# Performance work log

Hardware: AMD Instinct MI355X
Metric: run time of the kernel (lower is better)

The kernel has to match this reference:

```python
import math
import jax, jax.numpy as jnp
from jax import lax

D_MODEL = 1024
BATCH = 16
SEQ = 256
DEPTH = 2
DEC_BATCH = 4
DEC_SEQ = 2048
PAST_LEN = 512

GRID_W = 64
EPS = 1e-6
N_MOD = 6
CHUNK = 128
A_GROUPS = 4
A_GROUP_W = 128
A_WIDTH = A_GROUPS * A_GROUP_W
LRU_BLOCKS = 8
LRU_BLOCK_W = 64
LRU_WIDTH = LRU_BLOCKS * LRU_BLOCK_W
CONV_W = 4
LRU_C = 8.0
ATT_HEADS = 4
ATT_HD = 64
ATT_VD = 2 * ATT_HD
ATT_WIDTH = ATT_HEADS * ATT_VD
Q_BLOCK = 128
ROPE_BASE = 10000.0
ROPE_AXIS_DIM = ATT_HD // 2
ROPE_FREQS = ROPE_AXIS_DIM // 2
N_BRANCH = 3
IN_SPLITS = (A_WIDTH, 2 * A_WIDTH, 2 * A_WIDTH + LRU_WIDTH, 2 * A_WIDTH + 2 * LRU_WIDTH,
             2 * A_WIDTH + 2 * LRU_WIDTH + ATT_WIDTH, 2 * A_WIDTH + 2 * LRU_WIDTH + 2 * ATT_WIDTH,
             2 * A_WIDTH + 2 * LRU_WIDTH + 3 * ATT_WIDTH)
IN_WIDTH = IN_SPLITS[-1] + N_BRANCH * D_MODEL
PEER_HEADS = 8
N_KEYS = 128
N_EXPERTS = N_KEYS * N_KEYS
PEER_QDIM = 256
PEER_HALF = PEER_QDIM // 2
PEER_TOPK = 16
TOKEN_BLOCK = 128


def rmsnorm(x, gain):
    xf = x.astype(jnp.float32)
    y = xf * lax.rsqrt(jnp.mean(xf * xf, axis=-1, keepdims=True) + EPS)
    return (y * gain.astype(jnp.float32)).astype(x.dtype)


def axial_rope_tables(rows):
    row_ids = jnp.repeat(jnp.arange(rows), GRID_W).astype(jnp.float32)
    col_ids = jnp.tile(jnp.arange(GRID_W), rows).astype(jnp.float32)
    inv_freq = ROPE_BASE ** (-jnp.arange(ROPE_FREQS, dtype=jnp.float32) / ROPE_FREQS)
    ang_r = (row_ids[:, None] * inv_freq)[:, None, None, :]
    ang_c = (col_ids[:, None] * inv_freq)[:, None, None, :]
    return (jnp.cos(ang_r), jnp.sin(ang_r), jnp.cos(ang_c), jnp.sin(ang_c))


def rotate(x, cos, sin):
    x1, x2 = x[..., :ROPE_FREQS], x[..., ROPE_FREQS:]
    return jnp.concatenate([x1 * cos - x2 * sin, x1 * sin + x2 * cos], axis=-1)


def apply_axial_rope(x, tabs):
    cos_r, sin_r, cos_c, sin_c = tabs
    xf = x.astype(jnp.float32)
    out = jnp.concatenate([rotate(xf[..., :ROPE_AXIS_DIM], cos_r, sin_r),
                           rotate(xf[..., ROPE_AXIS_DIM:], cos_c, sin_c)], axis=-1)
    return out.astype(x.dtype)


def chunk_mlp(u, v, g_v, w_s, b_s):
    b, s, _ = u.shape
    vn = rmsnorm(v, g_v).reshape(b, s // CHUNK, CHUNK, A_GROUPS, A_GROUP_W)
    mixed = jnp.einsum('gpq,bnqgc->bnpgc', w_s, vn) + b_s.T[None, None, :, :, None]
    return u * mixed.reshape(b, s, A_WIDTH)


def centred_conv(x, w, bias):
    s = x.shape[1]
    left = CONV_W // 2
    xp = jnp.pad(x, ((0, 0), (left, CONV_W - 1 - left), (0, 0)))
    return sum(xp[:, j:j + s] * w[j] for j in range(CONV_W)) + bias


def blockdiag(x, w):
    xb = x.reshape(x.shape[:-1] + (LRU_BLOCKS, LRU_BLOCK_W))
    return jnp.einsum('bshi,hij->bshj', xb, w).reshape(x.shape)


def linear_scan(a, bx, h0):
    def combine(left, right):
        a_l, b_l = left
        a_r, b_r = right
        return a_l * a_r, a_r * b_l + b_r
    a_cum, b_cum = lax.associative_scan(combine, (a, bx), axis=1)
    return a_cum * h0[:, None, :] + b_cum


def lru_direction(xc, p, d, h0):
    xf = xc.astype(jnp.float32)
    r = jax.nn.sigmoid(blockdiag(xf, p['lru_w_r'][d]) + p['lru_b_r'][d])
    i = jax.nn.sigmoid(blockdiag(xf, p['lru_w_i'][d]) + p['lru_b_i'][d])
    log_a = -LRU_C * r * jax.nn.softplus(-p['lru_lam'][d].astype(jnp.float32))
    bx = jnp.sqrt(-jnp.expm1(2.0 * log_a)) * (i * xf)
    hs = linear_scan(jnp.exp(log_a), bx, h0.astype(jnp.float32))
    return hs, hs[:, -1]


def diff_attention(q, k, v, lam):
    b, sq, h = q.shape[0], q.shape[1], q.shape[2]
    nb = sq // Q_BLOCK
    qb = q.reshape(b, nb, Q_BLOCK, h, 2, ATT_HD).transpose(1, 0, 2, 3, 4, 5)
    scale = ATT_HD ** -0.5

    def one_block(qblk):
        s = jnp.einsum('bqhtd,bkhtd->bhtqk', qblk, k).astype(jnp.float32) * scale
        prob = jax.nn.softmax(s, axis=-1)
        w = prob[:, :, 0] - lam * prob[:, :, 1]
        return jnp.einsum('bhqk,bkhd->bqhd', w.astype(v.dtype), v)

    out = lax.map(one_block, qb)
    return out.transpose(1, 0, 2, 3, 4).reshape(b, sq, h, ATT_VD)


def peer(h, wq, sub_keys, u_tab, v_tab):
    b, s, d = h.shape
    blocks = h.reshape(-1, TOKEN_BLOCK, d)

    def one_block(xb):
        q = (xb @ wq).reshape(TOKEN_BLOCK, PEER_HEADS, 2, PEER_HALF)
        s1 = jnp.einsum('thd,kd->thk', q[:, :, 0], sub_keys[0]).astype(jnp.float32)
        s2 = jnp.einsum('thd,kd->thk', q[:, :, 1], sub_keys[1]).astype(jnp.float32)
        v1, i1 = lax.top_k(s1, PEER_TOPK)
        v2, i2 = lax.top_k(s2, PEER_TOPK)
        n_cand = PEER_TOPK * PEER_TOPK
        cand_s = (v1[..., :, None] + v2[..., None, :]).reshape(TOKEN_BLOCK, PEER_HEADS, n_cand)
        cand_i = (i1[..., :, None] * N_KEYS + i2[..., None, :]).reshape(TOKEN_BLOCK, PEER_HEADS, n_cand)
        top_s, pos = lax.top_k(cand_s, PEER_TOPK)
        idx = jnp.take_along_axis(cand_i, pos, axis=-1)
        gate = jax.nn.softmax(top_s, axis=-1)
        u_e = jnp.take(u_tab, idx, axis=0)
        act = jax.nn.gelu(jnp.einsum('thkd,td->thk', u_e, xb).astype(jnp.float32))
        v_e = jnp.take(v_tab, idx, axis=0)
        return jnp.einsum('thk,thkd->td', (gate * act).astype(v_tab.dtype), v_e)

    out = lax.map(one_block, blocks)
    return out.reshape(b, s, d).astype(h.dtype)


def trunk_layer(x, cond, p, lam_init, rope, lru_h0, ctx_kv):
    b, s, _ = x.shape
    mod = (jax.nn.silu(cond) @ p['w_mod'] + p['b_mod'])[:, None, :]
    sh1, sc1, g1, sh2, sc2, g2 = jnp.split(mod, N_MOD, axis=-1)
    h = rmsnorm(x, p['norm1']) * (1.0 + sc1) + sh1
    a_u, a_v, r_x, r_g, q, k, v, br = jnp.split(h @ p['w_in'], IN_SPLITS, axis=-1)
    y_a = chunk_mlp(a_u, a_v, p['a_norm'], p['a_ws'], p['a_bs'])
    xc = centred_conv(r_x, p['lru_conv_w'], p['lru_conv_b'])
    if lru_h0 is None:
        zero = jnp.zeros((b, LRU_WIDTH), jnp.float32)
        lru_h0 = (zero, zero)
    hs_f, h_f = lru_direction(xc, p, 0, lru_h0[0])
    hs_b, h_b = lru_direction(jnp.flip(xc, axis=1), p, 1, lru_h0[1])
    y_b = (hs_f + jnp.flip(hs_b, axis=1)).astype(x.dtype) * jax.nn.gelu(r_g)
    q = q.reshape(b, s, ATT_HEADS, 2, ATT_HD)
    k = k.reshape(b, s, ATT_HEADS, 2, ATT_HD)
    v = v.reshape(b, s, ATT_HEADS, ATT_VD)
    ctx_state = (k.reshape(b, s, ATT_HEADS, ATT_VD), v, jnp.stack([h_f, h_b], axis=1))
    if rope is not None:
        q = apply_axial_rope(q, rope)
        k = apply_axial_rope(k, rope)
    if ctx_kv is not None:
        k_ctx, v_ctx = ctx_kv
        k = jnp.concatenate([k, k_ctx.reshape(b, -1, ATT_HEADS, 2, ATT_HD).astype(k.dtype)], axis=1)
        v = jnp.concatenate([v, v_ctx.astype(v.dtype)], axis=1)
    lp = p['att_lam']
    lam = jnp.exp(jnp.sum(lp[0] * lp[1])) - jnp.exp(jnp.sum(lp[2] * lp[3])) + lam_init
    o = diff_attention(q, k, v, lam)
    y_c = (rmsnorm(o, p['att_subln']) * (1.0 - lam_init)).reshape(b, s, ATT_WIDTH)
    g_a, g_b, g_c = jnp.split(jax.nn.sigmoid(br), N_BRANCH, axis=-1)
    merged = g_a * (y_a @ p['w_up_a']) + g_b * (y_b @ p['w_up_b']) + g_c * (y_c @ p['w_up_c'])
    x = x + g1 * (merged @ p['w_out'])
    h2 = rmsnorm(x, p['norm2']) * (1.0 + sc2) + sh2
    x = x + g2 * peer(h2, p['peer_wq'], p['peer_keys'], p['peer_u'], p['peer_v'])
    return x, ctx_state


def setup_inputs(seed: int = 0) -> dict:
    key = jax.random.key(seed)
    keys = jax.random.split(key, 40)
    f32 = jnp.float32

    def nrm(i, shape, scale):
        return jax.random.normal(keys[i], shape, f32) * scale

    a0 = jax.random.uniform(keys[13], (DEPTH, 2, LRU_WIDTH), f32, 0.9, 0.999)
    return {
        'x_prompt': nrm(0, (BATCH, SEQ, D_MODEL), 1.0),
        'x_sample': nrm(1, (DEC_BATCH, DEC_SEQ, D_MODEL), 1.0),
        'cache_k': nrm(2, (DEC_BATCH, DEPTH, PAST_LEN, ATT_HEADS, ATT_VD), 1.0),
        'cache_v': nrm(3, (DEC_BATCH, DEPTH, PAST_LEN, ATT_HEADS, ATT_VD), 1.0),
        'state_lru': nrm(4, (DEC_BATCH, DEPTH, 2, LRU_WIDTH), 0.5),
        'c': nrm(5, (DEC_BATCH, D_MODEL), 1.0),
        'c_ctx': nrm(6, (D_MODEL,), 1.0),
        'w_mod': nrm(7, (DEPTH, D_MODEL, N_MOD * D_MODEL), 0.5 * D_MODEL ** -0.5),
        'b_mod': nrm(8, (DEPTH, N_MOD * D_MODEL), 0.02),
        'norm1': 1.0 + nrm(9, (DEPTH, D_MODEL), 0.02),
        'norm2': 1.0 + nrm(10, (DEPTH, D_MODEL), 0.02),
        'w_in': nrm(11, (DEPTH, D_MODEL, IN_WIDTH), D_MODEL ** -0.5),
        'a_norm': 1.0 + nrm(12, (DEPTH, A_WIDTH), 0.02),
        'a_ws': nrm(14, (DEPTH, A_GROUPS, CHUNK, CHUNK), CHUNK ** -0.5),
        'a_bs': 1.0 + nrm(15, (DEPTH, A_GROUPS, CHUNK), 0.02),
        'lru_conv_w': nrm(16, (DEPTH, CONV_W, LRU_WIDTH), CONV_W ** -0.5),
        'lru_conv_b': nrm(17, (DEPTH, LRU_WIDTH), 0.02),
        'lru_w_r': nrm(18, (DEPTH, 2, LRU_BLOCKS, LRU_BLOCK_W, LRU_BLOCK_W), LRU_BLOCK_W ** -0.5),
        'lru_b_r': nrm(19, (DEPTH, 2, LRU_WIDTH), 0.1),
        'lru_w_i': nrm(20, (DEPTH, 2, LRU_BLOCKS, LRU_BLOCK_W, LRU_BLOCK_W), LRU_BLOCK_W ** -0.5),
        'lru_b_i': nrm(21, (DEPTH, 2, LRU_WIDTH), 0.1),
        'lru_lam': jnp.log(a0) - jnp.log1p(-a0),
        'att_lam': nrm(22, (DEPTH, 4, ATT_HD), 0.1),
        'att_subln': 1.0 + nrm(23, (DEPTH, ATT_VD), 0.02),
        'w_up_a': nrm(24, (DEPTH, A_WIDTH, D_MODEL), A_WIDTH ** -0.5),
        'w_up_b': nrm(25, (DEPTH, LRU_WIDTH, D_MODEL), LRU_WIDTH ** -0.5),
        'w_up_c': nrm(26, (DEPTH, ATT_WIDTH, D_MODEL), ATT_WIDTH ** -0.5),
        'w_out': nrm(27, (DEPTH, D_MODEL, D_MODEL), D_MODEL ** -0.5),
        'peer_wq': nrm(28, (DEPTH, D_MODEL, PEER_HEADS * PEER_QDIM), D_MODEL ** -0.5),
        'peer_keys': nrm(29, (DEPTH, 2, N_KEYS, PEER_HALF), PEER_HALF ** -0.5),
        'peer_u': nrm(30, (DEPTH, N_EXPERTS, D_MODEL), D_MODEL ** -0.5),
        'peer_v': nrm(31, (DEPTH, N_EXPERTS, D_MODEL), 0.25),
        'final_norm': 1.0 + nrm(32, (D_MODEL,), 0.02),
    }
# ... rest of the reference not shown
```

## Files before the change

kernel.hip:

```cpp
#include <hip/hip_runtime.h>
#include <hip/hip_cooperative_groups.h>
#include <cstdio>
#include <cstdint>
#include <cstring>
namespace cg = cooperative_groups;

typedef unsigned short u16;
typedef __attribute__((ext_vector_type(8))) short bf16x8;
typedef __attribute__((ext_vector_type(16))) float f32x16;

constexpr int T_CTX = 4096, T_ALL = 12288, DM = 1024, INW = 6656;
constexpr int OUT_YS = 4194304, OUT_K = 12582912, OUT_V = 16777216, OUT_LRU = 20971520;
constexpr int SMEM_BYTES = 75776;
constexpr int NPHASE = 20;

struct Params {
  const float* in[33];
  float* out;
  u16 *WtIn, *WtUpA, *WtUpB, *WtUpC, *WtOut, *WtQ, *KeysB, *AwsB, *LruWt, *PU, *PV;
  float *mod, *rope, *lam, *x;
  u16 *h, *proj, *hs, *ya, *yc, *Qb, *Kb, *Vt;
  int* pidx;
  float* pgate;
  u16* yb;
// ... 167 lines not shown
  for (int i = 0; i < 2; i++) {
    const int c0 = CONTIG ? lane * 16 + i * 8 : i * 512 + lane * 8;
    float4 a = *(const float4*)(xr + c0);
    float4 b = *(const float4*)(xr + c0 + 4);
    xv[i * 8 + 0] = a.x; xv[i * 8 + 1] = a.y; xv[i * 8 + 2] = a.z; xv[i * 8 + 3] = a.w;
    xv[i * 8 + 4] = b.x; xv[i * 8 + 5] = b.y; xv[i * 8 + 6] = b.z; xv[i * 8 + 7] = b.w;
  }
}

__device__ void tr_tile(const float* __restrict__ src, int R, int C, u16* __restrict__ dst, int tr, int tc, float* sT) {
  const int tid = get_tid();
  const int r0 = tr * 64, c0 = tc * 64;
  __syncthreads();
#pragma unroll
  for (int i = 0; i < 4; i++) {
    int r = (tid >> 4) + 16 * i, c4 = (tid & 15) * 4;
    float4 v = *(const float4*)(src + (size_t)(r0 + r) * C + c0 + c4);
    sT[r * 65 + c4 + 0] = v.x; sT[r * 65 + c4 + 1] = v.y; sT[r * 65 + c4 + 2] = v.z; sT[r * 65 + c4 + 3] = v.w;
  }
  __syncthreads();
  const int c = tid >> 2, rq = (tid & 3) * 16;
  uint32_t w[8];
#pragma unroll
  for (int j = 0; j < 8; j++) w[j] = pack2(sT[(rq + 2 * j) * 65 + c], sT[(rq + 2 * j + 1) * 65 + c]);
  u16* d = dst + (size_t)tr * C * 64 + (size_t)(c0 + c) * 64 + rq;
  *(uint4*)(d) = make_uint4(w[0], w[1], w[2], w[3]);
  *(uint4*)(d + 8) = make_uint4(w[4], w[5], w[6], w[7]);
}
__device__ __forceinline__ void cvt_item(const float* __restrict__ src, u16* __restrict__ dst, size_t item) {
  size_t o = item * 2048 + (size_t)get_tid() * 8;
  float4 a = *(const float4*)(src + o), b = *(const float4*)(src + o + 4);
  *(uint4*)(dst + o) = make_uint4(pack2(a.x, a.y), pack2(a.z, a.w), pack2(b.x, b.y), pack2(b.z, b.w));
}

typedef float f32x2 __attribute__((ext_vector_type(2)));
__device__ __forceinline__ void cvt8_item(const float* __restrict__ src, unsigned char* __restrict__ dst, size_t item, float scale) {
  const size_t o = item * 8192 + (size_t)get_tid() * 8;
  float4 a[4], b[4];
#pragma unroll
  for (int q = 0; q < 4; q++) { a[q] = *(const float4*)(src + o + q * 2048); b[q] = *(const float4*)(src + o + q * 2048 + 4); }
#pragma unroll
  for (int q = 0; q < 4; q++) {
    int w0 = __builtin_amdgcn_cvt_pk_fp8_f32(a[q].x * scale, a[q].y * scale, 0, false);
    w0 = __builtin_amdgcn_cvt_pk_fp8_f32(a[q].z * scale, a[q].w * scale, w0, true);
    int w1 = __builtin_amdgcn_cvt_pk_fp8_f32(b[q].x * scale, b[q].y * scale, 0, false);
    w1 = __builtin_amdgcn_cvt_pk_fp8_f32(b[q].z * scale, b[q].w * scale, w1, true);
    *(uint2*)(dst + o + q * 2048) = make_uint2((uint32_t)w0, (uint32_t)w1);
  }
}
__device__ __forceinline__ void cvt4_item(const float* __restrict__ src, unsigned char* __restrict__ dst, size_t item, float scale) {
  const size_t o = item * 8192 + (size_t)get_tid() * 8;
  float4 a[4], b[4];
#pragma unroll
  for (int q = 0; q < 4; q++) { a[q] = *(const float4*)(src + o + q * 2048); b[q] = *(const float4*)(src + o + q * 2048 + 4); }
#pragma unroll
  for (int q = 0; q < 4; q++) {
    unsigned w = 0;
    w = __builtin_amdgcn_cvt_scalef32_pk_fp4_f32(w, a[q].x * scale, a[q].y * scale, 1.0f, 0);
    w = __builtin_amdgcn_cvt_scalef32_pk_fp4_f32(w, a[q].z * scale, a[q].w * scale, 1.0f, 1);
    w = __builtin_amdgcn_cvt_scalef32_pk_fp4_f32(w, b[q].x * scale, b[q].y * scale, 1.0f, 2);
    w = __builtin_amdgcn_cvt_scalef32_pk_fp4_f32(w, b[q].z * scale, b[q].w * scale, 1.0f, 3);
    *(uint32_t*)(dst + ((o + q * 2048) >> 1)) = w;
  }
}
constexpr bool U_FP4 = true, V_FP4 = true;
constexpr float PU_SCALE = U_FP4 ? 48.f : 64.f, PV_SCALE = V_FP4 ? 6.f : 8.f;
constexpr int PU_ROWB = U_FP4 ? 512 : 1024, PV_ROWB = V_FP4 ? 512 : 1024;
__device__ void ph_prologue(const Params& p, char* smem) {
  const int tid = get_tid();
  float* sf = (float*)smem;
  constexpr int N_MODI = 192, N_MISC = 1, N_TR = 5696, N_KEYS = 32, N_AWS = 64, N_X = 0, N_PU = 4096, N_PV = 4096;
  constexpr int B_MISC = N_MODI, B_TR = B_MISC + N_MISC, B_KEYS = B_TR + N_TR, B_AWS = B_KEYS + N_KEYS, B_X = B_AWS + N_AWS,
                B_PU = B_X + N_X, B_PV = B_PU + N_PU, N_TOTAL = B_PV + N_PV;
  for (int it = blockIdx.x; it < N_TOTAL; it += gridDim.x) {
    if (it < N_MODI) {
      const int l = it / 96, n0 = (it % 96) * 64;
      __syncthreads();
      for (int e = tid; e < 5 * 1024; e += 256) {
        int c = e >> 10, k = e & 1023;
        float v = (c == 0) ? p.in[6][k] : p.in[5][(c - 1) * 1024 + k];
        sf[e] = v * sigmoidf_(v);
      }
      __syncthreads();
      const int col = tid & 63, kq = tid >> 6;
      const float* w = p.in[7] + (size_t)l * 1024 * 6144 + n0 + col;
      float a0 = 0, a1 = 0, a2 = 0, a3 = 0, a4 = 0;
#pragma unroll 16
      for (int k = kq * 256; k < kq * 256 + 256; k++) {
        float wv = w[(size_t)k * 6144];
        a0 += sf[k] * wv; a1 += sf[1024 + k] * wv; a2 += sf[2048 + k] * wv; a3 += sf[3072 + k] * wv; a4 += sf[4096 + k] * wv;
      }
      float* sr = sf + 5120;
      sr[(kq * 5 + 0) * 64 + col] = a0; sr[(kq * 5 + 1) * 64 + col] = a1; sr[(kq * 5 + 2) * 64 + col] = a2;
      sr[(kq * 5 + 3) * 64 + col] = a3; sr[(kq * 5 + 4) * 64 + col] = a4;
      __syncthreads();
      for (int e = tid; e < 320; e += 256) {
        int c = e >> 6, cc = e & 63;
        float s = sr[(0 * 5 + c) * 64 + cc] + sr[(1 * 5 + c) * 64 + cc] + sr[(2 * 5 + c) * 64 + cc] + sr[(3 * 5 + c) * 64 + cc];
        p.mod[((size_t)l * 5 + c) * 6144 + n0 + cc] = s + p.in[8][l * 6144 + n0 + cc];
      }
    } else if (it < B_TR) {
      for (int e = tid; e < 1536; e += 256) {
        int pos, f;
        if (e < 512) { pos = e >> 4; f = e & 15; } else { pos = (e - 512) >> 4; f = (e - 512) & 15; }
        float inv = powf(10000.f, -(float)f / 16.f);
        float ang = (float)pos * inv;
        p.rope[2 * e] = cosf(ang);
        p.rope[2 * e + 1] = sinf(ang);
      }
      if (tid < 128) {
        int l = tid >> 6, i = tid & 63;
        const float* lp = p.in[22] + l * 256;
        float s1 = wave_sum(lp[i] * lp[64 + i]);
        float s2 = wave_sum(lp[128 + i] * lp[192 + i]);
        if (i == 0) p.lam[l] = expf(s1) - expf(s2) + lam_init_of(l);
      }
    } else if (it < B_KEYS) {
      int j = it - B_TR;
      const int l = j / 2848; j -= l * 2848;
      if (j < 1664) tr_tile(p.in[11] + (size_t)l * 1024 * INW, 1024, INW, p.WtIn + (size_t)l * INW * 1024, j / 104, j % 104, sf);
      else if (j < 1792) { j -= 1664; tr_tile(p.in[24] + (size_t)l * 524288, 512, 1024, p.WtUpA + (size_t)l * 524288, j / 16, j % 16, sf); }
      else if (j < 1920) { j -= 1792; tr_tile(p.in[25] + (size_t)l * 524288, 512, 1024, p.WtUpB + (size_t)l * 524288, j / 16, j % 16, sf); }
      else if (j < 2048) { j -= 1920; tr_tile(p.in[26] + (size_t)l * 524288, 512, 1024, p.WtUpC + (size_t)l * 524288, j / 16, j % 16, sf); }
      else if (j < 2304) { j -= 2048; tr_tile(p.in[27] + (size_t)l * 1048576, 1024, 1024, p.WtOut + (size_t)l * 1048576, j / 16, j % 16, sf); }
      else if (j < 2816) { j -= 2304; tr_tile(p.in[28] + (size_t)l * 2097152, 1024, 2048, p.WtQ + (size_t)l * 2097152, j / 32, j % 32, sf); }
      else {
        j -= 2816;
        const int ri = j >> 4, dh = j & 15;
        tr_tile(p.in[ri ? 19 : 17] + (size_t)l * 65536 + dh * 4096, 64, 64, p.LruWt + (size_t)l * 131072 + (ri * 16 + dh) * 4096, 0, 0, sf);
      }
    } else if (it < B_AWS) {
      cvt_item(p.in[29], p.KeysB, it - B_KEYS);
    } else if (it < B_X) {
      cvt_item(p.in[13], p.AwsB, it - B_AWS);
    } else if (it < B_PV) {
      if (U_FP4) cvt4_item(p.in[30], (unsigned char*)p.PU, it - B_PU, PU_SCALE);
      else cvt8_item(p.in[30], (unsigned char*)p.PU, it - B_PU, PU_SCALE);
    } else {
      if (V_FP4) cvt4_item(p.in[31], (unsigned char*)p.PV, it - B_PV, PV_SCALE);
      else cvt8_item(p.in[31], (unsigned char*)p.PV, it - B_PV, PV_SCALE);
    }
  }
}

__device__ void ph_norm(const Params& p, int l, int which) {
  const int tid_ = get_tid(), lane = tid_ & 63, wave = tid_ >> 6;
  for (int t = blockIdx.x * 4 + wave; t < T_ALL; t += gridDim.x * 4) {
    float xv[16];
    load_row16(which == 0 ? in_xrow(p.in[0], p.in[1], t) : p.xmid + (size_t)t * DM, lane, xv);
    const float* m = p.mod + ((size_t)l * 5 + cond_of(t)) * 6144;
    if (which == 0) norm_emit(xv, lane, p.in[9] + l * DM, m + 1024, m, p.h, t, nullptr);
    else norm_emit(xv, lane, p.in[10] + l * DM, m + 4096, m + 3072, p.h, t, nullptr);
  }
}

__device__ void ph_gemm_in(const Params& p, int l, char* smem, const Blk& bk) {
  u16* sA = (u16*)smem; u16* sB = sA + 2 * 128 * LDS_STRIDE;
  const int tid_ = get_tid(), lane = tid_ & 63, wave = tid_ >> 6, wm = wave >> 1, wn = wave & 1;
  constexpr int NT = INW / 128;
  const int xcd = bk.xcd;
  for (int lt = bk.rank; lt < 12 * NT; lt += bk.nblk) {
    const int mt = xcd * 12 + lt % 12, nt = lt / 12;
    f32x16 acc[2][2];
    ACC_ZERO(acc);
    gemm_core<2>(p.h + (size_t)mt * 128 * 64, (size_t)T_ALL * 64, p.WtIn + (size_t)l * INW * DM + (size_t)nt * 128 * 64, (size_t)INW * 64, DM, acc, sA, sB);
    __syncthreads();
    stage_tile_bf16<2>(acc, sA, wm, wn, lane);
    __syncthreads();
    {
      const int tid = wave * 64 + lane;
#pragma unroll
      for (int q = 0; q < 8; q++) {
        const int idx = tid + 256 * q, row = idx >> 4, ch = idx & 15;
        *(uint4*)(p.proj + (size_t)(mt * 128 + row) * INW + nt * 128 + ch * 8) = *(const uint4*)(sA + row * 136 + ch * 8);
      }
    }
    if (mt * 128 < T_CTX && nt * 128 >= 2560 && nt * 128 < 3584) {
      float* ob = p.out + (nt * 128 < 3072 ? OUT_K - 2560 : OUT_V - 3072);
#pragma unroll
      for (int i = 0; i < 2; i++)
#pragma unroll
        for (int j = 0; j < 2; j++) {
// ... 242 lines not shown
    for (int u = tid; u < 2048; u += 256) {
      const int rr = u >> 5, vid = (u >> 1) & 15, ax = u & 1;
      const int isk = vid >> 3, head = (vid >> 1) & 3, half = vid & 1;
      const int s = s0 + rr;
      const u16* src = p.proj + (size_t)(tok0 + s) * INW + (isk ? 2560 : 2048) + head * 128 + half * 64 + ax * 32;
      uint4 w[4];
#pragma unroll
      for (int i = 0; i < 4; i++) w[i] = *(const uint4*)(src + i * 8);
      uint32_t ww[16] = {w[0].x, w[0].y, w[0].z, w[0].w, w[1].x, w[1].y, w[1].z, w[1].w,
                         w[2].x, w[2].y, w[2].z, w[2].w, w[3].x, w[3].y, w[3].z, w[3].w};
      float x1[16], x2[16];
#pragma unroll
      for (int i = 0; i < 8; i++) {
        x1[2 * i] = lo2f(ww[i]); x1[2 * i + 1] = hi2f(ww[i]);
        x2[2 * i] = lo2f(ww[8 + i]); x2[2 * i + 1] = hi2f(ww[8 + i]);
      }
      const float scl = isk ? 1.f : 0.125f * 1.4426950408889634f;
      float o1[16], o2[16];
      if (lat) {
        const float* tab = ax == 0 ? p.rope + 2 * ((s >> 6) * 16) : p.rope + 2 * (512 + (s & 63) * 16);
#pragma unroll
        for (int i = 0; i < 16; i++) {
          const float cs = tab[2 * i], sn = tab[2 * i + 1];
          o1[i] = (x1[i] * cs - x2[i] * sn) * scl;
          o2[i] = (x1[i] * sn + x2[i] * cs) * scl;
        }
      } else {
#pragma unroll
        for (int i = 0; i < 16; i++) { o1[i] = x1[i] * scl; o2[i] = x2[i] * scl; }
      }
      u16* dst = isk ? p.Kb + base + ((size_t)(head * 2 + half) * NK + s) * 64 + ax * 32
                     : p.Qb + (size_t)(tok0 + s) * 512 + head * 128 + half * 64 + ax * 32;
      *(uint4*)(dst) = make_uint4(pack2(o1[0], o1[1]), pack2(o1[2], o1[3]), pack2(o1[4], o1[5]), pack2(o1[6], o1[7]));
      *(uint4*)(dst + 8) = make_uint4(pack2(o1[8], o1[9]), pack2(o1[10], o1[11]), pack2(o1[12], o1[13]), pack2(o1[14], o1[15]));
      *(uint4*)(dst + 16) = make_uint4(pack2(o2[0], o2[1]), pack2(o2[2], o2[3]), pack2(o2[4], o2[5]), pack2(o2[6], o2[7]));
      *(uint4*)(dst + 24) = make_uint4(pack2(o2[8], o2[9]), pack2(o2[10], o2[11]), pack2(o2[12], o2[13]), pack2(o2[14], o2[15]));
    }
  } else {
    const float* ck = p.in[2] + ((size_t)((seq - 16) * 2 + l) * 512 + s0) * 512;
    for (int u = tid; u < 4096; u += 256) {
      const int rr = u >> 6, head = (u >> 4) & 3, half = (u >> 3) & 1, c8 = u & 7;
      const float* src = ck + (size_t)rr * 512 + head * 128 + half * 64 + c8 * 8;
      float4 a = *(const float4*)src, b = *(const float4*)(src + 4);
      u16* dst = p.Kb + base + ((size_t)(head * 2 + half) * NK + key0 + rr) * 64 + c8 * 8;
      *(uint4*)dst = make_uint4(pack2(a.x, a.y), pack2(a.z, a.w), pack2(b.x, b.y), pack2(b.z, b.w));
    }
  }
  for (int head = 0; head < 4; head++) {
    __syncthreads();
    for (int u = tid; u < 1024; u += 256) {
      const int rr = u >> 4, c8 = u & 15;
      uint4 o;
      if (CACHE) {
        const float* src = p.in[3] + ((size_t)((seq - 16) * 2 + l) * 512 + s0 + rr) * 512 + head * 128 + c8 * 8;
        float4 a = *(const float4*)src, b = *(const float4*)(src + 4);
        o = make_uint4(pack2(a.x, a.y), pack2(a.z, a.w), pack2(b.x, b.y), pack2(b.z, b.w));
      } else {
        o = *(const uint4*)(p.proj + (size_t)(tok0 + s0 + rr) * INW + 3072 + head * 128 + c8 * 8);
      }
      *(uint4*)(sV + rr * 136 + c8 * 8) = o;
    }
    __syncthreads();
    {
      const int dv = tid >> 1, kb0 = (tid & 1) * 2;
#pragma unroll
      for (int kk = 0; kk < 2; kk++) {
        const int kb = kb0 + kk;
        uint32_t w[8];
#pragma unroll
        for (int pp = 0; pp < 8; pp++) {
          const u16 a = sV[(kb * 16 + kperm(2 * pp)) * 136 + dv];
          const u16 b = sV[(kb * 16 + kperm(2 * pp + 1)) * 136 + dv];
          w[pp] = (uint32_t)a | ((uint32_t)b << 16);
        }
        u16* dst = p.Vt + base + (size_t)head * 128 * NK + (size_t)((key0 + kb * 16) >> 5) * 4096 + dv * 32 + (kb & 1) * 16;
        *(uint4*)dst = make_uint4(w[0], w[1], w[2], w[3]);
        *(uint4*)(dst + 8) = make_uint4(w[4], w[5], w[6], w[7]);
      }
    }
  }
}

__device__ void ph_mixers(const Params& p, int l, char* smem) {
  for (int it = blockIdx.x; it < 224; it += gridDim.x) {
    if (it < 192) {
      int j = it;
      if (j < 64) item_prep<false>(p, l, j >> 2, j & 3, smem);
      else { j -= 64; item_prep<false>(p, l, 16 + (j >> 5), j & 31, smem); }
    } else { int j = it - 192; item_prep<true>(p, l, 16 + (j >> 3), j & 7, smem); }
  }
}

__device__ void item_attn(const Params& p, int l, int seq, int head, int qb, char* smem) {
  const int tid_ = get_tid(), lane = tid_ & 63, wave = tid_ >> 6;
  const int qs = wave >> 1, hf = wave & 1;
  float* sO = (float*)smem;
  const bool lat = seq >= 16;
  const int NK = lat ? 2560 : 256;
  const int tok0 = lat ? T_CTX + (seq - 16) * 2048 : seq * 256;
  const size_t base = kv_base(seq);
  const int q0 = qb * 64 + qs * 32;
  const int ql = lane & 31, hh = lane >> 5;
  bf16x8 qf[4];
#pragma unroll
  for (int ks = 0; ks < 4; ks++)
    qf[ks] = *(const bf16x8*)(p.Qb + (size_t)(tok0 + q0 + ql) * 512 + head * 128 + hf * 64 + ks * 16 + hh * 8);
  f32x16 O[4];
#pragma unroll
  for (int mt = 0; mt < 4; mt++)
#pragma unroll
    for (int r = 0; r < 16; r++) O[mt][r] = 0.f;
  float m_ = 0.f, l_ = 0.f;
  f32x16 negm;
#pragma unroll
  for (int r = 0; r < 16; r++) negm[r] = 0.f;
  constexpr int KST = 64 * 72, VST = 128 * 40, STG = KST + VST;
  u16* sKV = (u16*)smem;
  const int tid = wave * 64 + lane;
  const u16* Kg0 = p.Kb + base + (size_t)(head * 2) * NK * 64 + tid * 8;
  const u16* Kg1 = Kg0 + (size_t)NK * 64;
  const u16* Vg = p.Vt + base + (size_t)head * 128 * NK + tid * 8;
  u16* wk0 = sKV + ((tid >> 3) & 31) * 72 + (tid & 7) * 8;
  u16* wk1 = wk0 + 32 * 72;
  u16* wv0 = sKV + KST + (tid >> 2) * 40 + (tid & 3) * 8;
  u16* wv1 = wv0 + 64 * 40;
  const u16* rk = sKV + (hf * 32 + ql) * 72 + hh * 8;
  const u16* rv = sKV + KST + ql * 40 + hh * 8;
#define BC(x) __builtin_bit_cast(bf16x8, x)
#define LD4(p) (*(const u32x4*)(p))
  const int nkt = NK / 32;
  u32x4 gk0 = LD4(Kg0), gk1 = LD4(Kg1), gv0 = LD4(Vg), gv1 = LD4(Vg + 2048);
  __syncthreads();
  *(u32x4*)wk0 = gk0; *(u32x4*)wk1 = gk1; *(u32x4*)wv0 = gv0; *(u32x4*)wv1 = gv1;
  {
    const int k1 = nkt > 1 ? 1 : 0;
    gk0 = LD4(Kg0 + (size_t)k1 * 2048); gk1 = LD4(Kg1 + (size_t)k1 * 2048);
    gv0 = LD4(Vg + (size_t)k1 * 4096); gv1 = LD4(Vg + (size_t)k1 * 4096 + 2048);
  }
  for (int kt = 0; kt < nkt; kt++) {
    __syncthreads();
    const int cur = (kt & 1) * STG, nxt = STG - cur;
    if (kt + 1 < nkt) {
      *(u32x4*)(wk0 + nxt) = gk0; *(u32x4*)(wk1 + nxt) = gk1; *(u32x4*)(wv0 + nxt) = gv0; *(u32x4*)(wv1 + nxt) = gv1;
    }
    {
      const int k2 = (kt + 2 < nkt) ? kt + 2 : nkt - 1;
      gk0 = LD4(Kg0 + (size_t)k2 * 2048); gk1 = LD4(Kg1 + (size_t)k2 * 2048);
      gv0 = LD4(Vg + (size_t)k2 * 4096); gv1 = LD4(Vg + (size_t)k2 * 4096 + 2048);
    }
    __builtin_amdgcn_sched_barrier(0);
    const bf16x8 kc0 = *(const bf16x8*)(rk + cur), kc1 = *(const bf16x8*)(rk + cur + 16), kc2 = *(const bf16x8*)(rk + cur + 32),
                 kc3 = *(const bf16x8*)(rk + cur + 48);
    const bf16x8 v0 = *(const bf16x8*)(rv + cur), v1 = *(const bf16x8*)(rv + cur + 16);
    const bf16x8 v2 = *(const bf16x8*)(rv + cur + 32 * 40), v3 = *(const bf16x8*)(rv + cur + 32 * 40 + 16);
    const bf16x8 v4 = *(const bf16x8*)(rv + cur + 64 * 40), v5 = *(const bf16x8*)(rv + cur + 64 * 40 + 16);
    const bf16x8 v6 = *(const bf16x8*)(rv + cur + 96 * 40), v7 = *(const bf16x8*)(rv + cur + 96 * 40 + 16);
    f32x16 s = __builtin_amdgcn_mfma_f32_32x32x16_bf16(kc0, qf[0], negm, 0, 0, 0);
    s = __builtin_amdgcn_mfma_f32_32x32x16_bf16(kc1, qf[1], s, 0, 0, 0);
    s = __builtin_amdgcn_mfma_f32_32x32x16_bf16(kc2, qf[2], s, 0, 0, 0);
    s = __builtin_amdgcn_mfma_f32_32x32x16_bf16(kc3, qf[3], s, 0, 0, 0);
    float mx = fmaxf(s[0], s[1]);
#pragma unroll
    for (int r = 2; r < 16; r += 2) mx = fmaxf(mx, fmaxf(s[r], s[r + 1]));
    mx = fmaxf(mx, __shfl_xor(mx, 32));
    if (kt == 0 || __builtin_amdgcn_ballot_w64(mx > 8.f) != 0ull) {
      const float d = kt == 0 ? mx : fmaxf(mx, 0.f);
      const float alpha = kt == 0 ? 1.f : __builtin_amdgcn_exp2f(-d);
      l_ *= alpha;
      m_ += d;
#pragma unroll
      for (int r = 0; r < 16; r++) { s[r] -= d; negm[r] = -m_; }
#pragma unroll
      for (int mt = 0; mt < 4; mt++)
#pragma unroll
        for (int r = 0; r < 16; r++) O[mt][r] *= alpha;
    }
    float rs = 0.f;
#pragma unroll
    for (int r = 0; r < 16; r++) { s[r] = __builtin_amdgcn_exp2f(s[r]); rs += s[r]; }
    rs += __shfl_xor(rs, 32);
    l_ += rs;
    bf16x8 pf0, pf1;
    {
      typedef uint32_t u32x4_ __attribute__((ext_vector_type(4)));
      u32x4_ w0, w1;
      w0[0] = pack2(s[0], s[1]); w0[1] = pack2(s[2], s[3]); w0[2] = pack2(s[4], s[5]); w0[3] = pack2(s[6], s[7]);
      w1[0] = pack2(s[8], s[9]); w1[1] = pack2(s[10], s[11]); w1[2] = pack2(s[12], s[13]); w1[3] = pack2(s[14], s[15]);
      pf0 = __builtin_bit_cast(bf16x8, w0);
      pf1 = __builtin_bit_cast(bf16x8, w1);
    }
    O[0] = __builtin_amdgcn_mfma_f32_32x32x16_bf16(v0, pf0, O[0], 0, 0, 0);
    O[0] = __builtin_amdgcn_mfma_f32_32x32x16_bf16(v1, pf1, O[0], 0, 0, 0);
    O[1] = __builtin_amdgcn_mfma_f32_32x32x16_bf16(v2, pf0, O[1], 0, 0, 0);
    O[1] = __builtin_amdgcn_mfma_f32_32x32x16_bf16(v3, pf1, O[1], 0, 0, 0);
    O[2] = __builtin_amdgcn_mfma_f32_32x32x16_bf16(v4, pf0, O[2], 0, 0, 0);
    O[2] = __builtin_amdgcn_mfma_f32_32x32x16_bf16(v5, pf1, O[2], 0, 0, 0);
    O[3] = __builtin_amdgcn_mfma_f32_32x32x16_bf16(v6, pf0, O[3], 0, 0, 0);
    O[3] = __builtin_amdgcn_mfma_f32_32x32x16_bf16(v7, pf1, O[3], 0, 0, 0);
    __builtin_amdgcn_sched_barrier(0);
  }
  const float lam = p.lam[l];
  const float sc = hf == 0 ? 1.f / l_ : lam / l_;
  __syncthreads();
  if (hf == 1) {
#pragma unroll
    for (int mt = 0; mt < 4; mt++)
#pragma unroll
      for (int r = 0; r < 16; r++) sO[(qs * 64 + mt * 16 + r) * 64 + lane] = O[mt][r] * sc;
  }
  __syncthreads();
  if (hf == 0) {
    float ss = 0.f;
#pragma unroll
    for (int mt = 0; mt < 4; mt++)
#pragma unroll
      for (int r = 0; r < 16; r++) {
        const float o = O[mt][r] * sc - sO[(qs * 64 + mt * 16 + r) * 64 + lane];
        O[mt][r] = o;
        ss += o * o;
      }
    ss += __shfl_xor(ss, 32);
    const float rstd = rsqrtf(ss * (1.f / 128.f) + 1e-6f) * (1.f - lam_init_of(l));
    const float* sub = p.in[23] + l * 128;
    const int tq = tok0 + q0 + ql;
#pragma unroll
    for (int mt = 0; mt < 4; mt++)
#pragma unroll
      for (int g = 0; g < 4; g++) {
        const int dv = mt * 32 + 8 * g + 4 * hh;
        const float4 sb = *(const float4*)(sub + dv);
        uint2 o;
        o.x = pack2(O[mt][4 * g] * rstd * sb.x, O[mt][4 * g + 1] * rstd * sb.y);
        o.y = pack2(O[mt][4 * g + 2] * rstd * sb.z, O[mt][4 * g + 3] * rstd * sb.w);
        *(uint2*)(p.yc + blk_off(tq, head * 128 + dv)) = o;
      }
  }
}

__device__ void ph_attn(const Params& p, int l, char* smem) {
  for (int it = blockIdx.x; it < 1920; it += gridDim.x) {
    if (it < 512) item_attn(p, l, 16 + (it >> 7), (it >> 5) & 3, it & 31, smem);
    else if (it < 1024) { int j = it - 512; item_lru(p, l, 16 + (j >> 7), (j >> 4) & 7, (j >> 3) & 1, j & 7, smem); }
    else if (it < 1280) { int j = it - 1024; item_lru(p, l, j >> 4, 0, (j >> 3) & 1, j & 7, smem); }
    else if (it < 1536) { int j = it - 1280; item_attn(p, l, j >> 4, (j >> 2) & 3, j & 3, smem); }
    else { int j = it - 1536; item_chunk_mlp(p, l, j >> 2, j & 3, smem); }
  }
}
__device__ void ph_combine(const Params& p, int l) {
  for (int it = blockIdx.x + 768; it < 768 + 384; it += gridDim.x) {
    {
      const int tid = get_tid();
      const int c = (tid & 63) * 8, tl = tid >> 6;
      const int t0 = (it - 768) * 32;
      float hinf[8], hinb[8];
#pragma unroll
      for (int j = 0; j < 8; j++) { hinf[j] = 0.f; hinb[j] = 0.f; }
      const bool latc = t0 >= T_CTX;
      if (latc) {
        const int sq = (t0 - T_CTX) >> 11, spos = (t0 - T_CTX) & 2047;
#pragma unroll
        for (int d = 0; d < 2; d++) {
          const int sg = (d == 0 ? spos : 2047 - spos) >> 8;
          float hin[8];
          const float* h0 = p.in[4] + ((sq * 2 + l) * 2 + d) * 512 + c;
#pragma unroll
          for (int j = 0; j < 8; j++) hin[j] = h0[j];
          const float* st = p.segtot + (((size_t)sq * 2 + d) * 8) * 2 * 512 + c;
          for (int j2 = 0; j2 < sg; j2++) {
            const float4 a0 = *(const float4*)(st + j2 * 1024), a1 = *(const float4*)(st + j2 * 1024 + 4);
            const float4 b0 = *(const float4*)(st + j2 * 1024 + 512), b1 = *(const float4*)(st + j2 * 1024 + 516);
            hin[0] = a0.x * hin[0] + b0.x; hin[1] = a0.y * hin[1] + b0.y; hin[2] = a0.z * hin[2] + b0.z; hin[3] = a0.w * hin[3] + b0.w;
            hin[4] = a1.x * hin[4] + b1.x; hin[5] = a1.y * hin[5] + b1.y; hin[6] = a1.z * hin[6] + b1.z; hin[7] = a1.w * hin[7] + b1.w;
          }
#pragma unroll
          for (int j = 0; j < 8; j++) { if (d == 0) hinf[j] = hin[j]; else hinb[j] = hin[j]; }
        }
      }
#pragma unroll 2
      for (int i = 0; i < 8; i++) {
        const int t = t0 + tl + 4 * i;
        const size_t o = (size_t)t * 512 + c;
        const uint4 f = *(const uint4*)(p.hs + o), b = *(const uint4*)(p.hs + (size_t)T_ALL * 512 + o);
        const uint4 g = *(const uint4*)(p.proj + (size_t)t * INW + 1536 + c);
        float hv[8];
        hv[0] = lo2f(f.x) + lo2f(b.x); hv[1] = hi2f(f.x) + hi2f(b.x); hv[2] = lo2f(f.y) + lo2f(b.y); hv[3] = hi2f(f.y) + hi2f(b.y);
        hv[4] = lo2f(f.z) + lo2f(b.z); hv[5] = hi2f(f.z) + hi2f(b.z); hv[6] = lo2f(f.w) + lo2f(b.w); hv[7] = hi2f(f.w) + hi2f(b.w);
        if (latc) {
          const uint4 af = *(const uint4*)(p.acum + o), ab = *(const uint4*)(p.acum + (size_t)T_ALL * 512 + o);
          hv[0] += lo2f(af.x) * hinf[0] + lo2f(ab.x) * hinb[0]; hv[1] += hi2f(af.x) * hinf[1] + hi2f(ab.x) * hinb[1];
          hv[2] += lo2f(af.y) * hinf[2] + lo2f(ab.y) * hinb[2]; hv[3] += hi2f(af.y) * hinf[3] + hi2f(ab.y) * hinb[3];
          hv[4] += lo2f(af.z) * hinf[4] + lo2f(ab.z) * hinb[4]; hv[5] += hi2f(af.z) * hinf[5] + hi2f(ab.z) * hinb[5];
          hv[6] += lo2f(af.w) * hinf[6] + lo2f(ab.w) * hinb[6]; hv[7] += hi2f(af.w) * hinf[7] + hi2f(ab.w) * hinb[7];
        }
        uint4 oo;
        oo.x = pack2(hv[0] * gelu_tanh(lo2f(g.x)), hv[1] * gelu_tanh(hi2f(g.x)));
        oo.y = pack2(hv[2] * gelu_tanh(lo2f(g.y)), hv[3] * gelu_tanh(hi2f(g.y)));
        oo.z = pack2(hv[4] * gelu_tanh(lo2f(g.z)), hv[5] * gelu_tanh(hi2f(g.z)));
        oo.w = pack2(hv[6] * gelu_tanh(lo2f(g.w)), hv[7] * gelu_tanh(hi2f(g.w)));
        *(uint4*)(p.yb + blk_off(t, c)) = oo;
      }
    }
  }
}

__device__ void ph_merge(const Params& p, int l, char* smem, const Blk& bk) {
  u16* sA = (u16*)smem; u16* sB = sA + 2 * 128 * LDS_STRIDE;
  const int tid_ = get_tid(), lane = tid_ & 63, wave = tid_ >> 6, wm = wave >> 1, wn = wave & 1;
  const int xcd = bk.xcd;
  for (int lt = bk.rank; lt < 12 * 16; lt += bk.nblk) {
    const int mt = xcd * 12 + lt % 12, nt = lt / 12;
    const int n = nt * 64 + wn * 32 + (lane & 31);
    f32x16 mg[2][1];
#pragma unroll
    for (int i = 0; i < 2; i++)
#pragma unroll
      for (int r = 0; r < 16; r++) mg[i][0][r] = 0.f;
#pragma unroll 1
    for (int br = 0; br < 3; br++) {
      const u16* A = (br == 0 ? p.ya : br == 1 ? p.yb : p.yc) + (size_t)mt * 128 * 64;
      const u16* W = (br == 0 ? p.WtUpA : br == 1 ? p.WtUpB : p.WtUpC) + (size_t)l * 524288 + (size_t)nt * 64 * 64;
      f32x16 acc[2][1];
#pragma unroll
      for (int i = 0; i < 2; i++)
#pragma unroll
        for (int r = 0; r < 16; r++) acc[i][0][r] = 0.f;
      gemm_core<1>(A, (size_t)T_ALL * 64, W, (size_t)1024 * 64, 512, acc, sA, sB);
      __syncthreads();
      {
        const int tid = get_tid();
#pragma unroll
        for (int q = 0; q < 4; q++) {
          const int row = (tid >> 3) + 32 * q, c8 = (tid & 7) * 8;
          *(uint4*)(sA + row * LDS_STRIDE + c8) =
// ... 350 lines not shown
            w[e] = *(const uint4*)(PU + (size_t)idx * 1024 + lane * 16);
          }
#pragma unroll
          for (int e = 0; e < 8; e++) part[eg * 8 + e] = dot16_fp8(w[e], hx);
          __builtin_amdgcn_sched_barrier(0);
        }
        const float p1 = reduce16(part, b5, b4, b3, b2);
        sW[head * 64 + lane] = p.pgate[(size_t)t * 128 + head * 16 + me] * gelu_tanh(p1 * (1.f / PU_SCALE)) * (1.f / PV_SCALE);
        __builtin_amdgcn_sched_barrier(0);
      }
    }
#pragma unroll 1
    for (int head = 0; head < 8; head += (V_FP4 ? 2 : 1)) {
      const int myidx = p.pidx[(size_t)t * 128 + head * 16 + (lane & 31)];
      const float wgh = sW[head * 64 + lane];
      if (V_FP4) {
        const float wgh1 = sW[(head + 1) * 64 + lane];
        uint2 w[32];
#pragma unroll
        for (int e = 0; e < 32; e++) {
          const int idx = __builtin_amdgcn_readlane(myidx, e);
          w[e] = *(const uint2*)(PV + (size_t)idx * 512 + lane * 8);
        }
        __builtin_amdgcn_sched_barrier(0);
#pragma unroll
        for (int e = 0; e < 32; e++) {
          const float c = __uint_as_float(__builtin_amdgcn_readlane(__float_as_uint(e < 16 ? wgh : wgh1), 4 * (e & 15)));
          axpy16_fp4(w[e], c, acc2);
        }
      } else {
        uint4 w[16];
#pragma unroll
        for (int e = 0; e < 16; e++) {
          const int idx = __builtin_amdgcn_readlane(myidx, e);
          w[e] = *(const uint4*)(PV + (size_t)idx * 1024 + lane * 16);
        }
        __builtin_amdgcn_sched_barrier(0);
#pragma unroll
        for (int e = 0; e < 16; e++) {
          const float c = __uint_as_float(__builtin_amdgcn_readlane(__float_as_uint(wgh), 4 * e));
          axpy16_fp8(w[e], c, acc);
        }
      }
      __builtin_amdgcn_sched_barrier(0);
    }
    if (V_FP4) {
#pragma unroll
      for (int j = 0; j < 8; j++) { acc[2 * j] = acc2[j][0]; acc[2 * j + 1] = acc2[j][1]; }
    }
    float xv[16];
    load_row16<true>(p.xmid + (size_t)t * DM, lane, xv);
    const float* m = p.mod + ((size_t)l * 5 + cond_of(t)) * 6144 + 5120 + lane * 16;
#pragma unroll
    for (int q = 0; q < 4; q++) {
      const float4 g = *(const float4*)(m + 4 * q);
      xv[4 * q] += g.x * acc[4 * q]; xv[4 * q + 1] += g.y * acc[4 * q + 1];
      xv[4 * q + 2] += g.z * acc[4 * q + 2]; xv[4 * q + 3] += g.w * acc[4 * q + 3];
    }
    if (l == 0) {
#pragma unroll
      for (int q = 0; q < 4; q++)
        *(float4*)(p.x + (size_t)t * DM + lane * 16 + 4 * q) = make_float4(xv[4 * q], xv[4 * q + 1], xv[4 * q + 2], xv[4 * q + 3]);
      const float* m1 = p.mod + ((size_t)1 * 5 + cond_of(t)) * 6144;
      norm_emit<true>(xv, lane, p.in[9] + DM, m1 + 1024, m1, p.h, t, nullptr);
    } else {
      norm_emit<true>(xv, lane, p.in[32], nullptr, nullptr, nullptr, 0, p.out + (size_t)t * DM);
    }
  }
}

template <int S>
__device__ __forceinline__ void run_stage(const Params& p, int l, char* smem, const Blk& bk) {
  if (S == 0) ph_prologue(p, smem);
  else if (S == 1) ph_norm(p, 0, 0);
  else if (S == 2) ph_gemm_in(p, l, smem, bk);
  else if (S == 3) ph_mixers(p, l, smem);
  else if (S == 4) ph_attn(p, l, smem);
  else if (S == 5) ph_merge(p, l, smem, bk);
  else if (S == 6) ph_out(p, l, smem, bk);
  else if (S == 7) ph_norm(p, l, 1);
  else if (S == 8) ph_peer_q(p, l, smem, bk);
  else if (S == 9) ph_route(p, l, smem);
  else if (S == 10) ph_gather(p, l, smem);
  else if (S == 11) ph_combine(p, l);
}

template <int S>
__global__ void __launch_bounds__(256, 2) k_stage(Params p, int l) {
  __shared__ __align__(16) char smem[SMEM_BYTES];
  Blk bk; bk.xcd = blockIdx.x & 7; bk.rank = blockIdx.x >> 3; bk.nblk = gridDim.x >> 3;
  run_stage<S>(p, l, smem, bk);
}

__device__ __forceinline__ unsigned at_ld(unsigned* p) { return __hip_atomic_load(p, __ATOMIC_RELAXED, __HIP_MEMORY_SCOPE_AGENT); }
__device__ __forceinline__ unsigned at_add(unsigned* p, unsigned v) { return __hip_atomic_fetch_add(p, v, __ATOMIC_RELAXED, __HIP_MEMORY_SCOPE_AGENT); }
__device__ __forceinline__ void gbar(unsigned* base, int xcd, unsigned nblk_x, unsigned k, bool phys = false) {
  asm volatile("s_waitcnt vmcnt(0)" ::: "memory");
  __syncthreads();
  if (threadIdx.x == 0) {
    if (!phys) {
      __builtin_amdgcn_fence(__ATOMIC_RELEASE, "agent");
      asm volatile("s_waitcnt vmcnt(0)" ::: "memory");
    }
    unsigned* xarr = base + 64 * (1 + xcd);
    unsigned* xgen = base + 64 * (9 + xcd);
    const unsigned prev = at_add(xarr, 1u);
    if (prev == k * nblk_x - 1u) {
      if (phys) {
        __builtin_amdgcn_fence(__ATOMIC_RELEASE, "agent");
        asm volatile("s_waitcnt vmcnt(0)" ::: "memory");
      }
      at_add(base, 1u);
      while (at_ld(base) < 8u * k) __builtin_amdgcn_s_sleep(1);
      __hip_atomic_store(xgen, k, __ATOMIC_RELAXED, __HIP_MEMORY_SCOPE_AGENT);
    } else {
      while (at_ld(xgen) < k) __builtin_amdgcn_s_sleep(2);
    }
    __builtin_amdgcn_fence(__ATOMIC_ACQUIRE, "agent");
    asm volatile("s_waitcnt vmcnt(0)" ::: "memory");
  }
  __syncthreads();
}
#define STAGE(S, L) for (int r_ = 0; r_ < p.reps[S]; r_++) { run_stage<S>(p, L, smem, bk); epoch += 1; gbar(bctr, bk.xcd, (unsigned)bk.nblk, epoch, phys); }
template <int L>
__device__ __forceinline__ void run_layer(const Params& p, char* smem, unsigned* bctr, unsigned& epoch, const Blk& bk, const bool phys) {
  STAGE(2, L) STAGE(3, L) STAGE(4, L) STAGE(11, L) STAGE(5, L) STAGE(6, L) STAGE(7, L) STAGE(8, L) STAGE(9, L) STAGE(10, L)
}
__global__ void __launch_bounds__(256, 2) mega(Params p) {
  __shared__ __align__(16) char smem[SMEM_BYTES];
  cg::grid_group grid = cg::this_grid();
  Blk bk;
  {
    int* sI = (int*)smem;
    if (threadIdx.x == 0) {
      const int x = (int)(__builtin_amdgcn_s_getreg((3 << 11) | 20) & 7u);
      sI[0] = x;
      sI[1] = atomicAdd(&p.xcnt[x], 1);
    }
    __syncthreads();
    bk.xcd = __builtin_amdgcn_readfirstlane(sI[0]);
    bk.rank = __builtin_amdgcn_readfirstlane(sI[1]);
    bk.nblk = 0;
    __syncthreads();
  }
  unsigned* bctr = (unsigned*)p.xcnt + 64;
  unsigned epoch = 0;
  bool phys = false;
  {
    const Blk bk0 = {0, 0, 1};
    run_stage<0>(p, 0, smem, bk0);
    if (p.reps[0] < 0) grid.sync();
    gbar(bctr + 64 * 40, (int)(blockIdx.x & 7), gridDim.x >> 3, 1u);
  }
  {
    int mine = 0, mn = 1 << 30, tot = 0;
#pragma unroll
    for (int x = 0; x < 8; x++) {
      const int c = __hip_atomic_load(&p.xcnt[x], __ATOMIC_RELAXED, __HIP_MEMORY_SCOPE_AGENT);
      mine = (x == bk.xcd) ? c : mine;
      mn = c < mn ? c : mn;
      tot += c;
    }
    phys = mn > 0 && tot == (int)gridDim.x;
    if (phys) bk.nblk = mine;
    else { bk.xcd = blockIdx.x & 7; bk.rank = blockIdx.x >> 3; bk.nblk = gridDim.x >> 3; }
  }
  STAGE(1, 0)
  run_layer<0>(p, smem, bctr, epoch, bk, phys);
  run_layer<1>(p, smem, bctr, epoch, bk, phys);
}

extern "C" void kernel_launch(void* const* d_in, const int* in_sizes, int n_in, void* d_out, int out_size, void* d_ws,
                              size_t ws_size, hipStream_t stream) {
  Params p;
  memset(&p, 0, sizeof(p));
  for (int i = 0; i < 33; i++) p.in[i] = (const float*)d_in[i];
  p.out = (float*)d_out;
  char* w = (char*)d_ws;
  size_t off = 0;
  auto alloc = [&](size_t bytes) { char* r = w + off; off += (bytes + 255) & ~(size_t)255; return r; };
  p.WtIn = (u16*)alloc((size_t)2 * INW * 1024 * 2);
  p.WtUpA = (u16*)alloc((size_t)2 * 524288 * 2);
  p.WtUpB = (u16*)alloc((size_t)2 * 524288 * 2);
  p.WtUpC = (u16*)alloc((size_t)2 * 524288 * 2);
  p.WtOut = (u16*)alloc((size_t)2 * 1048576 * 2);
  p.WtQ = (u16*)alloc((size_t)2 * 2097152 * 2);
  p.KeysB = (u16*)alloc((size_t)2 * 32768 * 2);
  p.AwsB = (u16*)alloc((size_t)2 * 65536 * 2);
  p.LruWt = (u16*)alloc((size_t)2 * 131072 * 2);
  p.PU = (u16*)alloc((size_t)2 * 16384 * 1024);
  p.PV = (u16*)alloc((size_t)2 * 16384 * 1024);
  p.mod = (float*)alloc((size_t)2 * 5 * 6144 * 4);
  p.rope = (float*)alloc((size_t)3072 * 4);
  p.lam = (float*)alloc(256);
  p.x = (float*)alloc((size_t)T_ALL * DM * 4);
  p.h = (u16*)alloc((size_t)T_ALL * DM * 2);
  p.proj = (u16*)alloc((size_t)T_ALL * INW * 2);
  p.hs = (u16*)alloc((size_t)2 * T_ALL * 512 * 2);
  p.ya = (u16*)alloc((size_t)T_ALL * 512 * 2);
  p.yc = (u16*)alloc((size_t)T_ALL * 512 * 2);
  p.Qb = (u16*)alloc((size_t)T_ALL * 512 * 2);
  p.Kb = (u16*)alloc((size_t)7340032 * 2);
  p.Vt = (u16*)alloc((size_t)7340032 * 2);
  p.pidx = (int*)alloc((size_t)T_ALL * 128 * 4);
  p.pgate = (float*)alloc((size_t)T_ALL * 128 * 4);
  p.acum = (u16*)alloc((size_t)2 * T_ALL * 512 * 2);
  p.segtot = (float*)alloc((size_t)4 * 2 * 8 * 2 * 512 * 4);
  p.xcnt = (int*)alloc(16384);
  hipMemsetAsync(p.xcnt, 0, 16384, stream);
  p.yb = (u16*)p.pidx;
  p.xmid = (float*)((char*)p.proj + ((size_t)64 << 20));
  { const int reps[12] = {1, 1, 1, 1, 1, 1, 1, 1, 1, 1, 1, 1}; for (int i = 0; i < 12; i++) p.reps[i] = reps[i]; }
  if (off > ws_size) fprintf(stderr, "workspace too small: need %zu have %zu\n", off, ws_size);
  static int grid_blocks = 0;
  if (!grid_blocks) {
    int dev = 0, cus = 0, per_cu = 0;
    hipGetDevice(&dev);
    hipDeviceGetAttribute(&cus, hipDeviceAttributeMultiprocessorCount, dev);
    hipOccupancyMaxActiveBlocksPerMultiprocessor(&per_cu, mega, 256, 0);
    if (per_cu > 2) per_cu = 2;
    grid_blocks = cus * per_cu;
  }
  void* args[] = {&p};
  hipError_t e = hipLaunchCooperativeKernel((void*)mega, dim3(grid_blocks), dim3(256), args, 0, stream);
  if (e != hipSuccess) fprintf(stderr, "cooperative launch failed: %s (grid %d)\n", hipGetErrorString(e), grid_blocks);
}
```

Baseline: 2.233 ms.

## Move RG-LRU and chunk-MLP items into mixer stage and merge combine into attention stage

Reschedules work across the persistent megakernel's stages. The RG-LRU scan and chunked gMLP items move from the attention stage into the mixer stage alongside prep. The former combine stage is folded into the attention stage, which removes one grid-wide barrier per layer. The adaLN modulation GEMV in the prologue is also rewritten to use float4 weight loads with 16 k-groups instead of scalar loads with 4. This depends on the moved items only needing outputs that already exist when the mixer stage runs, and it changes per-stage load balance.

```diff
diff --git a/kernel.hip b/kernel.hip
--- a/kernel.hip
+++ b/kernel.hip
@@ -273,22 +273,34 @@
         sf[e] = v * sigmoidf_(v);
       }
       __syncthreads();
-      const int col = tid & 63, kq = tid >> 6;
-      const float* w = p.in[7] + (size_t)l * 1024 * 6144 + n0 + col;
-      float a0 = 0, a1 = 0, a2 = 0, a3 = 0, a4 = 0;
-#pragma unroll 16
-      for (int k = kq * 256; k < kq * 256 + 256; k++) {
-        float wv = w[(size_t)k * 6144];
-        a0 += sf[k] * wv; a1 += sf[1024 + k] * wv; a2 += sf[2048 + k] * wv; a3 += sf[3072 + k] * wv; a4 += sf[4096 + k] * wv;
+      const int col4 = (tid & 15) * 4, kg = tid >> 4;
+      const float* w = p.in[7] + (size_t)l * 1024 * 6144 + n0 + col4;
+      float a[5][4];
+#pragma unroll
+      for (int c = 0; c < 5; c++)
+#pragma unroll
+        for (int q = 0; q < 4; q++) a[c][q] = 0.f;
+#pragma unroll 8
+      for (int k = kg * 64; k < kg * 64 + 64; k++) {
+        const float4 wv = *(const float4*)(w + (size_t)k * 6144);
+#pragma unroll
+        for (int c = 0; c < 5; c++) {
+          const float sv = sf[c * 1024 + k];
+          a[c][0] += sv * wv.x; a[c][1] += sv * wv.y; a[c][2] += sv * wv.z; a[c][3] += sv * wv.w;
+        }
       }
       float* sr = sf + 5120;
-      sr[(kq * 5 + 0) * 64 + col] = a0; sr[(kq * 5 + 1) * 64 + col] = a1; sr[(kq * 5 + 2) * 64 + col] = a2;
-      sr[(kq * 5 + 3) * 64 + col] = a3; sr[(kq * 5 + 4) * 64 + col] = a4;
+#pragma unroll
+      for (int c = 0; c < 5; c++)
+#pragma unroll
+        for (int q = 0; q < 4; q++) sr[(kg * 5 + c) * 64 + col4 + q] = a[c][q];
       __syncthreads();
       for (int e = tid; e < 320; e += 256) {
         int c = e >> 6, cc = e & 63;
-        float s = sr[(0 * 5 + c) * 64 + cc] + sr[(1 * 5 + c) * 64 + cc] + sr[(2 * 5 + c) * 64 + cc] + sr[(3 * 5 + c) * 64 + cc];
-        p.mod[((size_t)l * 5 + c) * 6144 + n0 + cc] = s + p.in[8][l * 6144 + n0 + cc];
+        float sm = 0.f;
+#pragma unroll
+        for (int g = 0; g < 16; g++) sm += sr[(g * 5 + c) * 64 + cc];
+        p.mod[((size_t)l * 5 + c) * 6144 + n0 + cc] = sm + p.in[8][l * 6144 + n0 + cc];
       }
     } else if (it < B_TR) {
       for (int e = tid; e < 1536; e += 256) {
@@ -697,12 +709,16 @@
 }
 
 __device__ void ph_mixers(const Params& p, int l, char* smem) {
-  for (int it = blockIdx.x; it < 224; it += gridDim.x) {
-    if (it < 192) {
-      int j = it;
+  for (int it0 = blockIdx.x; it0 < 768 + 608; it0 += gridDim.x) {
+    const int it = it0 < 768 ? it0 : it0 - 768 + 320;
+    if (it0 < 512) item_lru(p, l, 16 + (it0 >> 7), (it0 >> 4) & 7, (it0 >> 3) & 1, it0 & 7, smem);
+    else if (it0 < 768) { int j = it0 - 512; item_lru(p, l, j >> 4, 0, (j >> 3) & 1, j & 7, smem); }
+    else if (it < 704) { int j = it - 320; item_chunk_mlp(p, l, j >> 2, j & 3, smem); }
+    else if (it < 896) {
+      int j = it - 704;
       if (j < 64) item_prep<false>(p, l, j >> 2, j & 3, smem);
       else { j -= 64; item_prep<false>(p, l, 16 + (j >> 5), j & 31, smem); }
-    } else { int j = it - 192; item_prep<true>(p, l, 16 + (j >> 3), j & 7, smem); }
+    } else { int j = it - 896; item_prep<true>(p, l, 16 + (j >> 3), j & 7, smem); }
   }
 }
 
@@ -853,17 +869,10 @@
 }
 
 __device__ void ph_attn(const Params& p, int l, char* smem) {
-  for (int it = blockIdx.x; it < 1920; it += gridDim.x) {
+  for (int it = blockIdx.x; it < 768 + 384; it += gridDim.x) {
     if (it < 512) item_attn(p, l, 16 + (it >> 7), (it >> 5) & 3, it & 31, smem);
-    else if (it < 1024) { int j = it - 512; item_lru(p, l, 16 + (j >> 7), (j >> 4) & 7, (j >> 3) & 1, j & 7, smem); }
-    else if (it < 1280) { int j = it - 1024; item_lru(p, l, j >> 4, 0, (j >> 3) & 1, j & 7, smem); }
-    else if (it < 1536) { int j = it - 1280; item_attn(p, l, j >> 4, (j >> 2) & 3, j & 3, smem); }
-    else { int j = it - 1536; item_chunk_mlp(p, l, j >> 2, j & 3, smem); }
-  }
-}
-__device__ void ph_combine(const Params& p, int l) {
-  for (int it = blockIdx.x + 768; it < 768 + 384; it += gridDim.x) {
-    {
+    else if (it < 768) { int j = it - 512; item_attn(p, l, j >> 4, (j >> 2) & 3, j & 3, smem); }
+    else {
       const int tid = get_tid();
       const int c = (tid & 63) * 8, tl = tid >> 6;
       const int t0 = (it - 768) * 32;
@@ -1380,7 +1389,6 @@
   else if (S == 8) ph_peer_q(p, l, smem, bk);
   else if (S == 9) ph_route(p, l, smem);
   else if (S == 10) ph_gather(p, l, smem);
-  else if (S == 11) ph_combine(p, l);
 }
 
 template <int S>
@@ -1422,7 +1430,7 @@
 #define STAGE(S, L) for (int r_ = 0; r_ < p.reps[S]; r_++) { run_stage<S>(p, L, smem, bk); epoch += 1; gbar(bctr, bk.xcd, (unsigned)bk.nblk, epoch, phys); }
 template <int L>
 __device__ __forceinline__ void run_layer(const Params& p, char* smem, unsigned* bctr, unsigned& epoch, const Blk& bk, const bool phys) {
-  STAGE(2, L) STAGE(3, L) STAGE(4, L) STAGE(11, L) STAGE(5, L) STAGE(6, L) STAGE(7, L) STAGE(8, L) STAGE(9, L) STAGE(10, L)
+  STAGE(2, L) STAGE(3, L) STAGE(4, L) STAGE(5, L) STAGE(6, L) STAGE(7, L) STAGE(8, L) STAGE(9, L) STAGE(10, L)
 }
 __global__ void __launch_bounds__(256, 2) mega(Params p) {
   __shared__ __align__(16) char smem[SMEM_BYTES];
@@ -1447,7 +1455,7 @@
   {
     const Blk bk0 = {0, 0, 1};
     run_stage<0>(p, 0, smem, bk0);
-    if (p.reps[0] < 0) grid.sync();
+    if (p.reps[11] < 0) grid.sync();
     gbar(bctr + 64 * 40, (int)(blockIdx.x & 7), gridDim.x >> 3, 1u);
   }
   {
@@ -1508,7 +1516,7 @@
   hipMemsetAsync(p.xcnt, 0, 16384, stream);
   p.yb = (u16*)p.pidx;
   p.xmid = (float*)((char*)p.proj + ((size_t)64 << 20));
-  { const int reps[12] = {1, 1, 1, 1, 1, 1, 1, 1, 1, 1, 1, 1}; for (int i = 0; i < 12; i++) p.reps[i] = reps[i]; }
+  { const int reps[12] = {1, 1, 1, 1, 1, 1, 1, 1, 1, 1, 1, 0}; for (int i = 0; i < 12; i++) p.reps[i] = reps[i]; }
   if (off > ws_size) fprintf(stderr, "workspace too small: need %zu have %zu\n", off, ws_size);
   static int grid_blocks = 0;
   if (!grid_blocks) {
```

Result: faster. 2.153 ms (-3.6%).
